# Performance work log

Measured on AMD Instinct MI355X. Metric: run time of the kernel, lower is better.

The kernel has to match this reference:

```python
import jax, jax.numpy as jnp
from jax import lax

D_MODEL = 1024
BATCH = 16
SEQ = 256
DEPTH = 4
DEC_BATCH = 4
DEC_SEQ = 4096
PAST_LEN = 512

GRID_W = 64
D_MIX = D_MODEL
N_DIR = 2
RW_HEADS = 4
RW_HEAD = 64
RW_W = RW_HEADS * RW_HEAD
RW_DECAY_RANK = 64
RW_A_RANK = 64
RW_GATE_RANK = 128
RW_GN_EPS = 64e-5
RW_IN = 3 * RW_W + N_DIR * RW_DECAY_RANK + N_DIR * RW_A_RANK + RW_GATE_RANK
MLA_HEADS = 8
MLA_NOPE = 64
MLA_ROPE = 32
MLA_V = 64
MLA_Q_RANK = 256
MLA_KV_RANK = 128
MLA_SCALE = (MLA_NOPE + MLA_ROPE) ** -0.5
ROPE_BASE = 10000.0
ROPE_AXIS_PAIRS = MLA_ROPE // 4
Q_BLOCK = 128
GM_GROUPS = 4
GM_GROUP_W = 64
GM_W = GM_GROUPS * GM_GROUP_W
CHUNK = 128
N_IN = RW_IN + MLA_Q_RANK + MLA_KV_RANK + MLA_ROPE + 2 * GM_W
D_FF = -(-8 * D_MODEL // (3 * 256)) * 256
ALPHA = (2 * DEPTH) ** 0.25
BETA = (8 * DEPTH) ** -0.25
F32 = jnp.float32


def _layer_norm(x, g, b, eps=1e-5):
    xf = x.astype(F32)
    mu = jnp.mean(xf, -1, keepdims=True)
    var = jnp.mean(jnp.square(xf - mu), -1, keepdims=True)
    return ((xf - mu) * lax.rsqrt(var + eps) * g + b).astype(x.dtype)


def _rms_norm(x, g, eps=1e-6):
    xf = x.astype(F32)
    return (xf * lax.rsqrt(jnp.mean(xf * xf, -1, keepdims=True) + eps) * g).astype(x.dtype)


def _axial_rope_tables(n_tok):
    rows = n_tok // GRID_W
    rr, cc = jnp.meshgrid(jnp.arange(rows), jnp.arange(GRID_W), indexing='ij')
    rr = rr.reshape(-1).astype(F32)
    cc = cc.reshape(-1).astype(F32)
    inv = ROPE_BASE ** (-jnp.arange(ROPE_AXIS_PAIRS, dtype=F32) / ROPE_AXIS_PAIRS)
    ang = jnp.concatenate([rr[:, None] * inv, cc[:, None] * inv], -1)
    return jnp.cos(ang), jnp.sin(ang)


def _apply_rope(x, cos, sin):
    half = x.shape[-1] // 2
    x1 = x[..., :half].astype(F32)
    x2 = x[..., half:].astype(F32)
    return jnp.concatenate([x1 * cos - x2 * sin, x1 * sin + x2 * cos], -1).astype(x.dtype)


def _centred_conv3(z, w):
    zp = jnp.pad(z, ((0, 0), (1, 1), (0, 0)))
    return zp[:, :-2] * w[0] + zp[:, 1:-1] * w[1] + zp[:, 2:] * w[2]


def _adaln(cond, w, b):
    return jnp.einsum('bd,de->be', jax.nn.silu(cond), w) + b


def _split_proj(h, w_in, rw_conv):
    z = jnp.einsum('btd,dn->btn', h, w_in)
    z_rw = _centred_conv3(z[..., :RW_IN], rw_conv)
    o = RW_IN
    zq = z[..., o:o + MLA_Q_RANK]
    o += MLA_Q_RANK
    zkv = z[..., o:o + MLA_KV_RANK]
    o += MLA_KV_RANK
    zkr = z[..., o:o + MLA_ROPE]
    o += MLA_ROPE
    zu = z[..., o:o + GM_W]
    zv = z[..., o + GM_W:o + 2 * GM_W]
    return z_rw, zq, zkv, zkr, zu, zv


def _rwkv7_bidir(z, s0, p):
    B, T, _ = z.shape
    H, N = RW_HEADS, RW_HEAD
    r = z[..., :RW_W]
    k = z[..., RW_W:2 * RW_W]
    v = z[..., 2 * RW_W:3 * RW_W]
    o = 3 * RW_W
    xw = z[..., o:o + N_DIR * RW_DECAY_RANK].reshape(B, T, N_DIR, RW_DECAY_RANK)
    o += N_DIR * RW_DECAY_RANK
    xa = z[..., o:o + N_DIR * RW_A_RANK].reshape(B, T, N_DIR, RW_A_RANK)
    o += N_DIR * RW_A_RANK
    xg = z[..., o:o + RW_GATE_RANK]
    w_log = -jax.nn.softplus(-(p['rw_w0'] + jnp.einsum('btdr,drc->btdc', jnp.tanh(xw), p['rw_w2']))) - 0.5
    decay = jnp.exp(-jnp.exp(w_log.astype(F32)))
    a = jax.nn.sigmoid(p['rw_a0'] + jnp.einsum('btdr,drc->btdc', xa, p['rw_a2']))
    g = jnp.einsum('btr,rc->btc', jax.nn.sigmoid(xg), p['rw_g2'])
    kk = (k * p['rw_kk']).reshape(B, T, H, N).astype(F32)
    kk = kk * lax.rsqrt(jnp.maximum(jnp.sum(kk * kk, -1, keepdims=True), 1e-24))
    k_d = k[:, :, None, :] * (1 + (a - 1) * p['rw_ka'])

    def per_dir(t):
        return jnp.moveaxis(t.reshape(B, T, N_DIR, H, N).astype(F32), 2, 0)

    def shared(t):
        return jnp.broadcast_to(t.reshape(B, T, H, N).astype(F32), (N_DIR, B, T, H, N))

    def time_major(t):
        return jnp.moveaxis(jnp.stack([t[0], t[1][:, ::-1]]), 2, 0)

    xs = tuple(time_major(t) for t in (shared(r), per_dir(decay), per_dir(k_d), shared(v), shared(kk), per_dir(a)))

    def step(S, inp):
        r_t, w_t, k_t, v_t, kk_t, a_t = inp
        s_kk = jnp.einsum('dbhvk,dbhk->dbhv', S, -kk_t)
        S = S * w_t[..., None, :] + s_kk[..., :, None] * (kk_t * a_t)[..., None, :] + v_t[..., :, None] * k_t[..., None, :]
        return S, jnp.einsum('dbhvk,dbhk->dbhv', S, r_t)

    s_fin, out = lax.scan(step, s0.astype(F32), xs)
    out = jnp.moveaxis(out, 0, 2)
    y = out[0] + out[1][:, ::-1]
    mu = jnp.mean(y, -1, keepdims=True)
    var = jnp.mean(jnp.square(y - mu), -1, keepdims=True)
    y = ((y - mu) * lax.rsqrt(var + RW_GN_EPS)).reshape(B, T, RW_W) * p['rw_gn_g'] + p['rw_gn_b']
    rk = jnp.sum(r.reshape(B, T, 1, H, N) * k_d.reshape(B, T, N_DIR, H, N) * p['rw_rk'], axis=(2, 4))[..., None]
    bonus = (rk * v.reshape(B, T, H, N)).reshape(B, T, RW_W).astype(F32)
    return ((y + bonus) * g).astype(z.dtype), s_fin


def _mla_qk(zq, zkv, zkr, p):
    B, T, _ = zq.shape
    q = jnp.einsum('btr,rn->btn', _rms_norm(zq, p['mla_q_norm']), p['mla_q_up'])
    q = q.reshape(B, T, MLA_HEADS, MLA_NOPE + MLA_ROPE)
    ckv = _rms_norm(zkv, p['mla_kv_norm'])
    return q[..., :MLA_NOPE], q[..., MLA_NOPE:], ckv, zkr


def _mla_expand(ckv, kv_up):
    B, T, _ = ckv.shape
    kv = jnp.einsum('btr,rn->btn', ckv, kv_up).reshape(B, T, MLA_HEADS, MLA_NOPE + MLA_V)
    return kv[..., :MLA_NOPE], kv[..., MLA_NOPE:]


def _mla_attend(q_nope, q_rope, k_nope, k_rope, v):
    B, Tq, H, _ = q_nope.shape
    nb = Tq // Q_BLOCK
    qn = jnp.swapaxes(q_nope.reshape(B, nb, Q_BLOCK, H, MLA_NOPE), 0, 1)
    qr = jnp.swapaxes(q_rope.reshape(B, nb, Q_BLOCK, H, MLA_ROPE), 0, 1)

    def block(args):
        qn_i, qr_i = args
        s = jnp.einsum('bqhd,bkhd->bhqk', qn_i, k_nope) + jnp.einsum('bqhr,bkr->bhqk', qr_i, k_rope)
        prob = jax.nn.softmax(s.astype(F32) * MLA_SCALE, axis=-1).astype(v.dtype)
        return jnp.einsum('bhqk,bkhd->bqhd', prob, v)

    o = lax.map(block, (qn, qr))
    return jnp.swapaxes(o, 0, 1).reshape(B, Tq, H * MLA_V)


def _chunk_mlp(zu, zv, p):
    B, T, _ = zu.shape
    u = jax.nn.gelu(zu)
    vf = jax.nn.gelu(zv).reshape(B, T, GM_GROUPS, GM_GROUP_W).astype(F32)
    mu = jnp.mean(vf, -1, keepdims=True)
    var = jnp.mean(jnp.square(vf - mu), -1, keepdims=True)
    vn = ((vf - mu) * lax.rsqrt(var + 1e-5)).reshape(B, T, GM_W) * p['gm_norm_g'] + p['gm_norm_b']
    vc = vn.astype(zu.dtype).reshape(B, T // CHUNK, CHUNK, GM_GROUPS, GM_GROUP_W)
    s = jnp.einsum('gpq,bnqgc->bnpgc', p['gm_ws'], vc) + p['gm_bs'].T[:, :, None]
    return u * s.reshape(B, T, GM_W)


def _swiglu(h, w_in, w_out):
    gu = jnp.einsum('btd,df->btf', h, w_in)
    return jnp.einsum('btf,fd->btd', jax.nn.silu(gu[..., :D_FF]) * gu[..., D_FF:], w_out)


def _trunk_layer(x, mod, p, s0, rope, ctx):
    shift1, scale1, gate1, shift2, scale2, gate2 = jnp.split(mod[:, None, :], 6, axis=-1)
    h = x * (1 + scale1) + shift1
    z_rw, zq, zkv, zkr, zu, zv = _split_proj(h, p['w_in'], p['rw_conv'])
    y_rw, s_fin = _rwkv7_bidir(z_rw, s0, p)
    q_nope, q_rope, ckv, krope = _mla_qk(zq, zkv, zkr, p)
    k_nope, v = _mla_expand(ckv, p['mla_kv_up'])
    k_rope = krope
    if rope is not None:
        cos, sin = rope
        q_rope = _apply_rope(q_rope, cos[:, None, :], sin[:, None, :])
        k_rope = _apply_rope(krope, cos, sin)
    if ctx is not None:
        ckv_c, krope_c = ctx
        k_nope_c, v_c = _mla_expand(ckv_c, p['mla_kv_up'])
        k_nope = jnp.concatenate([k_nope, k_nope_c], 1)
        k_rope = jnp.concatenate([k_rope, krope_c], 1)
        v = jnp.concatenate([v, v_c], 1)
    y_mla = _mla_attend(q_nope, q_rope, k_nope, k_rope, v)
    y_gm = _chunk_mlp(zu, zv, p)
    mix = jnp.einsum('btm,md->btd', jnp.concatenate([y_rw, y_mla, y_gm], -1), p['w_out'])
    x = _layer_norm(ALPHA * x + gate1 * mix, p['ln1_g'], p['ln1_b'])
    ff = _swiglu(x * (1 + scale2) + shift2, p['ffn_w_in'], p['ffn_w_out'])
    x = _layer_norm(ALPHA * x + gate2 * ff, p['ln2_g'], p['ln2_b'])
    return x, ckv, krope, s_fin


def setup_inputs(seed: int = 0) -> dict:
    key = jax.random.key(seed)
    ks = iter(jax.random.split(key, 48))
    L = DEPTH

    def nrm(shape, std):
        return std * jax.random.normal(next(ks), shape, F32)

    def gain(shape):
        return 1.0 + nrm(shape, 0.05)

    return {
        'x_prompt': nrm((BATCH, SEQ, D_MODEL), 1.0),
        'x_sample': nrm((DEC_BATCH, DEC_SEQ, D_MODEL), 1.0),
        'cache_ckv': nrm((DEC_BATCH, L, PAST_LEN, MLA_KV_RANK), 1.0),
        'cache_krope': nrm((DEC_BATCH, L, PAST_LEN, MLA_ROPE), 1.0),
        'state_rwkv': nrm((DEC_BATCH, L, N_DIR, RW_HEADS, RW_HEAD, RW_HEAD), 0.5),
        'c': nrm((DEC_BATCH, D_MODEL), 1.0),
        'c_ctx': nrm((D_MODEL,), 1.0),
        'ada_w': nrm((L, D_MODEL, 6 * D_MODEL), 0.5 * D_MODEL ** -0.5),
        'ada_b': nrm((L, 6 * D_MODEL), 0.02),
        'w_in': nrm((L, D_MODEL, N_IN), D_MODEL ** -0.5),
        'rw_conv': jnp.array([0.25, 0.5, 0.25], F32)[None, :, None] + nrm((L, 3, RW_IN), 0.05),
        'rw_w0': jax.random.uniform(next(ks), (L, N_DIR, RW_W), F32, -6.0, -1.0),
        'rw_w2': nrm((L, N_DIR, RW_DECAY_RANK, RW_W), 0.1 * RW_DECAY_RANK ** -0.5),
        'rw_a0': nrm((L, N_DIR, RW_W), 0.1),
        'rw_a2': nrm((L, N_DIR, RW_A_RANK, RW_W), 0.1 * RW_A_RANK ** -0.5),
        'rw_g2': nrm((L, RW_GATE_RANK, RW_W), RW_GATE_RANK ** -0.5),
        'rw_kk': 0.85 + nrm((L, RW_W), 0.05),
        'rw_ka': gain((L, RW_W)),
# ... rest of the reference not shown
```

## Files before the change

kernel.hip:

```cpp
#include <hip/hip_runtime.h>
#include <hip/hip_cooperative_groups.h>
#include <cstdint>
#include <cstdio>
namespace cg = cooperative_groups;

typedef unsigned short bf16_t;
typedef short bf16x8 __attribute__((ext_vector_type(8)));
typedef float f32x4 __attribute__((ext_vector_type(4)));
typedef float f32x2 __attribute__((ext_vector_type(2)));
typedef float f32x16 __attribute__((ext_vector_type(16)));
typedef unsigned u32x4 __attribute__((ext_vector_type(4)));
typedef unsigned u32x2 __attribute__((ext_vector_type(2)));

#define M_ALL 20480
#define M_CTX 4096
#define DM 1024
#define NIN 2080
#define DFF 2816
#define ALPHA_F 1.6817928305074290f
#define QSCALE (0.10206207261596575f * 1.4426950408889634f)
#define LAS __attribute__((address_space(3)))
#ifndef DUP_P2
#define DUP_P2 1
#endif
// ... 431 lines not shown
                for (int i = 0; i < 8; ++i) o[i] = tanhf_(o[i]);
            } else if (c >= 1024) {
#pragma unroll
                for (int i = 0; i < 8; ++i) o[i] = sigmoidf_(o[i]);
            }
            u32x4 w; w.x = pack2(o[0], o[1]); w.y = pack2(o[2], o[3]); w.z = pack2(o[4], o[5]); w.w = pack2(o[6], o[7]);
            const int tl = tg * 16 + tt;
            if (c < 768) *(u32x4*)(p.RKV + (size_t)row * 768 + c) = w;
            else if (c < 896) *(u32x4*)(XW + tl * 136 + (c - 768)) = w;
            else if (c < 1024) *(u32x4*)(XA + tl * 136 + (c - 896)) = w;
            else *(u32x4*)(XG + tl * 136 + (c - 1024)) = w;
            prev = cur; cur = nxt;
        }
    }
    __syncthreads();
#pragma unroll 1
    for (int mh = 0; mh < 10; ++mh) {
        const int mat = mh >> 1, nh = mh & 1;
        const int d = mat & 1; const bf16_t* As; const bf16_t* Bw; int kofs, nks, ldw;
        if (mat < 2) { As = XW; Bw = p.W2t + d * 256 * 64; kofs = d * 64; nks = 2; ldw = 64; }
        else if (mat < 4) { As = XA; Bw = p.A2t + d * 256 * 64; kofs = d * 64; nks = 2; ldw = 64; }
        else { As = XG; Bw = p.G2t; kofs = 0; nks = 4; ldw = 128; }
        f32x4 acc[4][2];
#pragma unroll
        for (int m = 0; m < 4; ++m)
#pragma unroll
            for (int n = 0; n < 2; ++n) acc[m][n] = (f32x4){0.f, 0.f, 0.f, 0.f};
#pragma unroll 1
        for (int ks = 0; ks < nks; ++ks) {
            bf16x8 af[4], bfr[2];
#pragma unroll
            for (int m = 0; m < 4; ++m) af[m] = *(const bf16x8*)(As + (m * 16 + fr) * 136 + kofs + ks * 32 + fq * 8);
#pragma unroll
            for (int n = 0; n < 2; ++n) bfr[n] = *(const bf16x8*)(Bw + (size_t)(wid * 64 + nh * 32 + n * 16 + fr) * ldw + ks * 32 + fq * 8);
#pragma unroll
            for (int m = 0; m < 4; ++m)
#pragma unroll
                for (int n = 0; n < 2; ++n) acc[m][n] = __builtin_amdgcn_mfma_f32_16x16x32_bf16(af[m], bfr[n], acc[m][n], 0, 0, 0);
        }
#pragma unroll
        for (int n = 0; n < 2; ++n) {
            const int c = wid * 64 + nh * 32 + n * 16 + fr;
            float bias = 0.f; if (mat < 2) bias = p.rw_w0[(l * 2 + d) * 256 + c]; else if (mat < 4) bias = p.rw_a0[(l * 2 + d) * 256 + c];
            bf16_t* dst; float mul;
            if (mat < 2) { dst = p.Ee + ((size_t)d * M_ALL + R0) * 256 + c; mul = 0.6065306597126334f; }
            else if (mat < 4) { dst = p.Aa + ((size_t)d * M_ALL + R0) * 256 + c; mul = 1.0f; }
            else { dst = p.Gg + (size_t)R0 * 256 + c; mul = 1.0f; }
#pragma unroll
            for (int m = 0; m < 4; ++m)
#pragma unroll
                for (int j = 0; j < 4; ++j) {
                    const float x = acc[m][n][j] + bias;
                    dst[(size_t)(m * 16 + fq * 4 + j) * 256] = f2bf(mat < 4 ? mul * sigmoidf_(x) : x);
                }
        }
    }
    __syncthreads();
}
__device__ __forceinline__ void rowscale128(const bf16_t* Z, int R0, int zoff, int ncols, float eps, float* rs) {
    const int tid = opaque_tid(); const int r = tid >> 1, half = tid & 1; const int per = ncols >> 1;
    const bf16_t* zp = Z + (size_t)(R0 + r) * NIN + zoff + half * per;
    float ss = 0.f;
    for (int i = 0; i < per; i += 8) { const u32x4 w = *(const u32x4*)(zp + i);
#pragma unroll
        for (int q = 0; q < 4; ++q) { const float a = lo_bf(w[q]), b = hi_bf(w[q]); ss += a * a + b * b; } }
    ss = dpp_add<0xB1>(ss);
    if (half == 0) rs[r] = rsqrtf(ss / (float)ncols + eps);
}
__device__ __forceinline__ void small_unit(const P& p, int l, int u) {
    const int tid = opaque_tid(), sub = tid >> 5, li = tid & 31;
    if (u < 2560) {
        const int row = u * 8 + sub; const bf16_t* zr = p.Z + (size_t)row * NIN;
        const u32x2 w = *(const u32x2*)(zr + ZKV + li * 4);
        const float z0 = lo_bf(w.x), z1 = hi_bf(w.x), z2 = lo_bf(w.y), z3 = hi_bf(w.y);
        float ss = z0 * z0 + z1 * z1 + z2 * z2 + z3 * z3; ss = red16(ss); ss += __shfl_xor(ss, 16);
        const float rsv = rsqrtf(ss * (1.0f / 128.0f) + 1e-6f);
        const float x1 = bf2f(zr[ZKR + (li & 15)]), x2 = bf2f(zr[ZKR + 16 + (li & 15)]);
        float val;
        if (row < M_CTX) {
            const int b = row >> 8, t = row & 255; const size_t o = ((size_t)(b * 4 + l) * 256 + t);
            const f32x4 g = *(const f32x4*)(p.kv_norm + l * 128 + li * 4);
            *(f32x4*)(p.out + 20971520 + o * 128 + li * 4) = (f32x4){z0 * rsv * g[0], z1 * rsv * g[1], z2 * rsv * g[2], z3 * rsv * g[3]};
            val = li < 16 ? x1 : x2;
            p.out[20971520 + 2097152 + o * 32 + li] = val;
        } else {
            const int t = (row - M_CTX) & 4095; const float cv = p.ropeC[t * 16 + (li & 15)], sv = p.ropeS[t * 16 + (li & 15)];
            val = li < 16 ? x1 * cv - x2 * sv : x1 * sv + x2 * cv;
        }
        const bf16_t bv = f2bf(val);
#pragma unroll
        for (int h = 0; h < 8; ++h) p.Kb[(size_t)row * 768 + h * 96 + 64 + li] = bv;
    } else {
        const int r = (u - 2560) * 8 + sub; const int b = r >> 9, t = r & 511;
        const bf16_t bv = f2bf(p.cache_krope[((size_t)(b * 4 + l) * 512 + t) * 32 + li]);
#pragma unroll
        for (int h = 0; h < 8; ++h) p.Kc[(size_t)r * 768 + h * 96 + 64 + li] = bv;
    }
}
__device__ __forceinline__ void gmlp_unit(const P& p, int l, int u, char* smem) {
    const int tid = opaque_tid(), lane = tid & 63, wid = tid >> 6, fr = lane & 15, fq = lane >> 4;
    const int R0 = (u >> 2) * 128, g = u & 3;
    bf16_t* VnT = (bf16_t*)smem;
    {
        const int tok = tid >> 1, half = tid & 1; const bf16_t* zp = p.Z + (size_t)(R0 + tok) * NIN + ZV + g * 64 + half * 32;
        float x[32];
#pragma unroll
        for (int i = 0; i < 4; ++i) { const u32x4 w = *(const u32x4*)(zp + i * 8);
#pragma unroll
            for (int q = 0; q < 4; ++q) { x[i * 8 + 2 * q] = geluf_(lo_bf(w[q])); x[i * 8 + 2 * q + 1] = geluf_(hi_bf(w[q])); } }
        float s = 0.f;
#pragma unroll
        for (int i = 0; i < 32; ++i) s += x[i];
        s = dpp_add<0xB1>(s); const float mu = s * (1.0f / 64.0f);
        float q2 = 0.f;
#pragma unroll
        for (int i = 0; i < 32; ++i) { const float d = x[i] - mu; q2 += d * d; }
        q2 = dpp_add<0xB1>(q2); const float rstd = rsqrtf(q2 * (1.0f / 64.0f) + 1e-5f);
        const float* gg = p.gm_g + l * 256 + g * 64 + half * 32; const float* gb = p.gm_b + l * 256 + g * 64 + half * 32;
#pragma unroll
        for (int i = 0; i < 32; ++i) VnT[(half * 32 + i) * 136 + tok] = f2bf((x[i] - mu) * rstd * gg[i] + gb[i]);
    }
    __syncthreads();
    f32x4 acc[2][4];
#pragma unroll
    for (int m = 0; m < 2; ++m)
#pragma unroll
        for (int n = 0; n < 4; ++n) acc[m][n] = (f32x4){0.f, 0.f, 0.f, 0.f};
    const bf16_t* Wg = p.WsB + g * 128 * 128;
#pragma unroll
    for (int ks = 0; ks < 4; ++ks) {
        bf16x8 af[2], bfr[4];
#pragma unroll
        for (int m = 0; m < 2; ++m) af[m] = *(const bf16x8*)(Wg + (wid * 32 + m * 16 + fr) * 128 + ks * 32 + fq * 8);
#pragma unroll
        for (int n = 0; n < 4; ++n) bfr[n] = *(const bf16x8*)(VnT + (n * 16 + fr) * 136 + ks * 32 + fq * 8);
#pragma unroll
        for (int m = 0; m < 2; ++m)
#pragma unroll
            for (int n = 0; n < 4; ++n) acc[m][n] = __builtin_amdgcn_mfma_f32_16x16x32_bf16(af[m], bfr[n], acc[m][n], 0, 0, 0);
    }
#pragma unroll
    for (int m = 0; m < 2; ++m)
#pragma unroll
        for (int j = 0; j < 4; ++j) {
            const int pp = wid * 32 + m * 16 + fq * 4 + j; const float bs = p.gm_bs[l * 512 + g * 128 + pp];
#pragma unroll
            for (int n = 0; n < 4; ++n) { const int c = n * 16 + fr;
                const float uu = geluf_(bf2f(p.Z[(size_t)(R0 + pp) * NIN + ZU + g * 64 + c]));
                p.hbmix[(size_t)(R0 + pp) * DM + 768 + g * 64 + c] = f2bf(uu * (acc[m][n][j] + bs)); }
        }
    __syncthreads();
}

__device__ __forceinline__ void scan_unit(const P& p, int l, int u, char* smem) {
    const int tid = opaque_tid(), lane = tid & 63, wid = tid >> 6;
    int b, T, row0; const bool lat = u < 128;
    if (lat) { b = u >> 5; T = 4096; row0 = M_CTX + b * 4096; } else { b = (u - 128) >> 5; T = 256; row0 = b * 256; }
    const int h = (u >> 3) & 3, d = (u >> 2) & 1, rsl = u & 3;
    float* W = (float*)smem; float* NKK = W + 2048; float* KKA = NKK + 2048; float* KD = KKA + 2048; float* RR = KD + 2048; float* VS = RR + 2048; float* OUTP = VS + 512;
    const int rl = lane >> 4, kq = lane & 15; const int r16 = wid * 4 + rl; const int row = rsl * 16 + r16;
    f32x4 S = (f32x4){0.f, 0.f, 0.f, 0.f};
    const size_t stoff = ((((size_t)b * 4 + l) * 2 + d) * 4 + h) * 4096 + row * 64 + kq * 4;
    if (lat) S = *(const f32x4*)(p.state_rwkv + stoff);
    const int tok = tid >> 3, cg8 = tid & 7;
    float kkp[8], kap[8];
#pragma unroll
    for (int i = 0; i < 8; ++i) { kkp[i] = p.rw_kk[l * 256 + h * 64 + cg8 * 8 + i]; kap[i] = p.rw_ka[l * 256 + h * 64 + cg8 * 8 + i]; }
    const int nch = T >> 5;
    u32x4 r8, k8, e8, a8, v8;
    int grow, grow_prev = 0; f32x2 oreg = (f32x2){0.f, 0.f};
    {
        const int sidx = tok; const int t = d ? T - 1 - sidx : sidx; grow = row0 + t;
        r8 = *(const u32x4*)(p.RKV + (size_t)grow * 768 + h * 64 + cg8 * 8);
        k8 = *(const u32x4*)(p.RKV + (size_t)grow * 768 + 256 + h * 64 + cg8 * 8);
        v8 = *(const u32x4*)(p.RKV + (size_t)grow * 768 + 512 + h * 64 + rsl * 16 + (cg8 & 1) * 8);
        e8 = *(const u32x4*)(p.Ee + ((size_t)d * M_ALL + grow) * 256 + h * 64 + cg8 * 8);
        a8 = *(const u32x4*)(p.Aa + ((size_t)d * M_ALL + grow) * 256 + h * 64 + cg8 * 8);
    }
    for (int ch = 0; ch < nch; ++ch) {
        {
            float kf[8], kkv[8], rf[8], ef[8], af[8];
#pragma unroll
            for (int q = 0; q < 4; ++q) { kf[2 * q] = lo_bf(k8[q]); kf[2 * q + 1] = hi_bf(k8[q]); rf[2 * q] = lo_bf(r8[q]); rf[2 * q + 1] = hi_bf(r8[q]);
                ef[2 * q] = lo_bf(e8[q]); ef[2 * q + 1] = hi_bf(e8[q]); af[2 * q] = lo_bf(a8[q]); af[2 * q + 1] = hi_bf(a8[q]); }
            float ss = 0.f;
#pragma unroll
            for (int i = 0; i < 8; ++i) { kkv[i] = kf[i] * kkp[i]; ss += kkv[i] * kkv[i]; }
            ss = red8(ss);
            const float inv = rsqrtf(fmaxf(ss, 1e-24f));
            f32x4 o0, o1; const int base = tok * 64 + cg8 * 8;
#pragma unroll
            for (int i = 0; i < 4; ++i) { o0[i] = __expf(-ef[i]); o1[i] = __expf(-ef[4 + i]); }
            *(f32x4*)(W + base) = o0; *(f32x4*)(W + base + 4) = o1;
#pragma unroll
            for (int i = 0; i < 4; ++i) { o0[i] = -kkv[i] * inv; o1[i] = -kkv[4 + i] * inv; }
            *(f32x4*)(NKK + base) = o0; *(f32x4*)(NKK + base + 4) = o1;
#pragma unroll
            for (int i = 0; i < 4; ++i) { o0[i] = kkv[i] * inv * af[i]; o1[i] = kkv[4 + i] * inv * af[4 + i]; }
            *(f32x4*)(KKA + base) = o0; *(f32x4*)(KKA + base + 4) = o1;
#pragma unroll
            for (int i = 0; i < 4; ++i) { o0[i] = kf[i] * (1.0f + (af[i] - 1.0f) * kap[i]); o1[i] = kf[4 + i] * (1.0f + (af[4 + i] - 1.0f) * kap[4 + i]); }
            *(f32x4*)(KD + base) = o0; *(f32x4*)(KD + base + 4) = o1;
#pragma unroll
            for (int i = 0; i < 4; ++i) { o0[i] = rf[i]; o1[i] = rf[4 + i]; }
            *(f32x4*)(RR + base) = o0; *(f32x4*)(RR + base + 4) = o1;
            if (cg8 < 2) {
#pragma unroll
                for (int q = 0; q < 4; ++q) { VS[tok * 16 + cg8 * 8 + 2 * q] = lo_bf(v8[q]); VS[tok * 16 + cg8 * 8 + 2 * q + 1] = hi_bf(v8[q]); }
            }
        }
        __syncthreads();
        if (ch > 0) *(f32x2*)(p.ydir + ((size_t)d * M_ALL + grow_prev) * 256 + h * 64 + rsl * 16 + cg8 * 2) = oreg;
        grow_prev = grow;
        if (ch + 1 < nch) {
            const int sidx = (ch + 1) * 32 + tok; const int t = d ? T - 1 - sidx : sidx; grow = row0 + t;
            r8 = *(const u32x4*)(p.RKV + (size_t)grow * 768 + h * 64 + cg8 * 8);
            k8 = *(const u32x4*)(p.RKV + (size_t)grow * 768 + 256 + h * 64 + cg8 * 8);
            v8 = *(const u32x4*)(p.RKV + (size_t)grow * 768 + 512 + h * 64 + rsl * 16 + (cg8 & 1) * 8);
            e8 = *(const u32x4*)(p.Ee + ((size_t)d * M_ALL + grow) * 256 + h * 64 + cg8 * 8);
            a8 = *(const u32x4*)(p.Aa + ((size_t)d * M_ALL + grow) * 256 + h * 64 + cg8 * 8);
        }
        {
            const float* Wq = W + kq * 4; const float* NKq = NKK + kq * 4; const float* KAq = KKA + kq * 4; const float* KDq = KD + kq * 4; const float* RRq = RR + kq * 4; const float* VSq = VS + r16;
            float* OPq = OUTP + r16 * 16 + kq;
            f32x4 wv[4], nkv[4], kav[4], kdv[4], rrv[4]; float vv[4];
#define SCAN_LD(slot, st) do { wv[slot] = *(const f32x4*)(Wq + (st) * 64); nkv[slot] = *(const f32x4*)(NKq + (st) * 64); kav[slot] = *(const f32x4*)(KAq + (st) * 64); \
        kdv[slot] = *(const f32x4*)(KDq + (st) * 64); rrv[slot] = *(const f32x4*)(RRq + (st) * 64); vv[slot] = VSq[(st) * 16]; } while (0)
            __builtin_amdgcn_s_setprio(3);
            SCAN_LD(0, 0); SCAN_LD(1, 1); SCAN_LD(2, 2);
#pragma unroll
            for (int s = 0; s < 32; ++s) {
                if (s + 3 < 32) SCAN_LD((s + 3) & 3, s + 3);
                const f32x4 w = wv[s & 3], nk = nkv[s & 3], ka = kav[s & 3], kd = kdv[s & 3], rr = rrv[s & 3]; const float v = vv[s & 3];
                float pd = fmaf(S[1], nk[1], S[0] * nk[0]) + fmaf(S[3], nk[3], S[2] * nk[2]);
                pd = red16(pd);
#pragma unroll
                for (int i = 0; i < 4; ++i) S[i] = fmaf(S[i], w[i], fmaf(pd, ka[i], v * kd[i]));
                OPq[s * 256] = fmaf(S[1], rr[1], S[0] * rr[0]) + fmaf(S[3], rr[3], S[2] * rr[2]);
            }
        }
        __builtin_amdgcn_s_setprio(0);
        __syncthreads();
        {
            const float* op = OUTP + (tok * 16 + cg8 * 2) * 16;
            f32x4 a0 = *(const f32x4*)(op), a1 = *(const f32x4*)(op + 4), a2 = *(const f32x4*)(op + 8), a3 = *(const f32x4*)(op + 12);
            f32x4 b0 = *(const f32x4*)(op + 16), b1 = *(const f32x4*)(op + 20), b2 = *(const f32x4*)(op + 24), b3 = *(const f32x4*)(op + 28);
            a0 = (a0 + a1) + (a2 + a3); b0 = (b0 + b1) + (b2 + b3);
            oreg = (f32x2){(a0[0] + a0[1]) + (a0[2] + a0[3]), (b0[0] + b0[1]) + (b0[2] + b0[3])};
        }
    }
    *(f32x2*)(p.ydir + ((size_t)d * M_ALL + grow_prev) * 256 + h * 64 + rsl * 16 + cg8 * 2) = oreg;
    if (!lat) *(f32x4*)(p.out + 20971520 + 2097152 + 524288 + stoff) = S;
    __syncthreads();
}

#define KS_STRIDE 104
#define VS_STRIDE 72
#define KS_BYTES (64 * KS_STRIDE * 2)
#define ATT_STAGE (KS_BYTES + 64 * VS_STRIDE * 2)
__device__ __forceinline__ void attn_unit(const P& p, int u, char* smem) {
    const int tid = opaque_tid(), lane = tid & 63, wid = tid >> 6, q = lane & 31, hf = lane >> 5;
    int b, h, qt, qrow0, krow0, nown, ntot, Tv; size_t vbase, vcbase = 0; int kcrow0 = 0;
    if (u < 1024) { b = u >> 8; h = (u >> 5) & 7; qt = u & 31; krow0 = M_CTX + b * 4096; qrow0 = krow0 + qt * 128; nown = 64; ntot = 72; Tv = 4096;
        vbase = 2097152 + (size_t)(b * 8 + h) * 64 * 4096; kcrow0 = b * 512; vcbase = (size_t)(b * 8 + h) * 64 * 512; }
    else { const int v = u - 1024; b = v >> 4; h = (v >> 1) & 7; qt = v & 1; krow0 = b * 256; qrow0 = krow0 + qt * 128; nown = 4; ntot = 4; Tv = 256; vbase = (size_t)(b * 8 + h) * 64 * 256; }
    bf16x8 qf[6];
    { const bf16_t* qp = p.Qb + (size_t)(qrow0 + wid * 32 + q) * 768 + h * 96 + hf * 8;
#pragma unroll
      for (int ks = 0; ks < 6; ++ks) qf[ks] = *(const bf16x8*)(qp + ks * 16); }
    f32x16 oT[2];
#pragma unroll
    for (int i = 0; i < 16; ++i) { oT[0][i] = 0.f; oT[1][i] = 0.f; }
    float mrun = -1e30f, lrun = 0.f;
    u32x4 rk[3], rv[2];
    int krow[3], kc[3];
#pragma unroll
    for (int i = 0; i < 3; ++i) { const int c = tid + 256 * i; krow[i] = c / 12; kc[i] = c % 12; }
    const int vdv0 = tid >> 3, vkc = tid & 7;
#define ATT_LOAD(kt) do { const bf16_t* kptr; const bf16_t* vptr; int vstr; \
        if ((kt) < nown) { kptr = p.Kb + (size_t)(krow0 + (kt) * 64) * 768 + h * 96; vptr = p.Vt + vbase + (kt) * 64; vstr = Tv; } \
        else { kptr = p.Kc + (size_t)(kcrow0 + ((kt) - nown) * 64) * 768 + h * 96; vptr = p.Vtc + vcbase + ((kt) - nown) * 64; vstr = 512; } \
        _Pragma("unroll") for (int i = 0; i < 3; ++i) rk[i] = *(const u32x4*)(kptr + (size_t)krow[i] * 768 + kc[i] * 8); \
        _Pragma("unroll") for (int i = 0; i < 2; ++i) rv[i] = *(const u32x4*)(vptr + (size_t)(vdv0 + 32 * i) * vstr + vkc * 8); } while (0)
#define ATT_STORE(buf) do { char* Ks_ = smem + (buf) * ATT_STAGE; char* Vs_ = Ks_ + KS_BYTES; \
        _Pragma("unroll") for (int i = 0; i < 3; ++i) *(u32x4*)(Ks_ + (krow[i] * KS_STRIDE + kc[i] * 8) * 2) = rk[i]; \
        _Pragma("unroll") for (int i = 0; i < 2; ++i) *(u32x4*)(Vs_ + ((vdv0 + 32 * i) * VS_STRIDE + vkc * 8) * 2) = rv[i]; } while (0)
    ATT_LOAD(0); ATT_STORE(0);
    __syncthreads();
    for (int kt = 0; kt < ntot; ++kt) {
        const bool more = kt + 1 < ntot;
        if (more) ATT_LOAD(kt + 1);
        const char* Ks = smem + (kt & 1) * ATT_STAGE; const char* Vs = Ks + KS_BYTES;
        f32x16 sT[2];
#pragma unroll
        for (int i = 0; i < 16; ++i) { sT[0][i] = 0.f; sT[1][i] = 0.f; }
#pragma unroll
        for (int kb = 0; kb < 2; ++kb)
#pragma unroll
            for (int ks = 0; ks < 6; ++ks) { const bf16x8 kf = *(const bf16x8*)(Ks + ((kb * 32 + q) * KS_STRIDE + ks * 16 + hf * 8) * 2);
                sT[kb] = __builtin_amdgcn_mfma_f32_32x32x16_bf16(kf, qf[ks], sT[kb], 0, 0, 0); }
        float mx = sT[0][0];
#pragma unroll
        for (int i = 1; i < 16; ++i) mx = fmaxf(mx, sT[0][i]);
#pragma unroll
        for (int i = 0; i < 16; ++i) mx = fmaxf(mx, sT[1][i]);
        mx = fmaxf(mx, __shfl_xor(mx, 32));
        const float mnew = fmaxf(mrun, mx); const float alpha = __builtin_amdgcn_exp2f(mrun - mnew); const bool resc = __any(mnew > mrun); mrun = mnew;
        float psum = 0.f; bf16x8 pf[2][2];
#pragma unroll
        for (int kb = 0; kb < 2; ++kb)
#pragma unroll
            for (int s = 0; s < 2; ++s) { float e[8];
#pragma unroll
                for (int j = 0; j < 8; ++j) { e[j] = __builtin_amdgcn_exp2f(sT[kb][8 * s + j] - mnew); psum += e[j]; }
                u32x4 w; w.x = pack2(e[0], e[1]); w.y = pack2(e[2], e[3]); w.z = pack2(e[4], e[5]); w.w = pack2(e[6], e[7]);
                pf[kb][s] = __builtin_bit_cast(bf16x8, w); }
        lrun = lrun * alpha + psum;
        if (resc) {
#pragma unroll
            for (int i = 0; i < 16; ++i) { oT[0][i] *= alpha; oT[1][i] *= alpha; }
        }
#pragma unroll
        for (int kb = 0; kb < 2; ++kb)
#pragma unroll
            for (int s = 0; s < 2; ++s)
#pragma unroll
                for (int db = 0; db < 2; ++db) {
                    const char* vp = Vs + ((db * 32 + q) * VS_STRIDE + kb * 32 + 16 * s + 4 * hf) * 2;
                    const u32x2 lo = *(const u32x2*)vp, hi = *(const u32x2*)(vp + 16);
                    const u32x4 w = (u32x4){lo.x, lo.y, hi.x, hi.y};
                    oT[db] = __builtin_amdgcn_mfma_f32_32x32x16_bf16(__builtin_bit_cast(bf16x8, w), pf[kb][s], oT[db], 0, 0, 0);
                }
        if (more) ATT_STORE((kt + 1) & 1);
        __syncthreads();
    }
    const float lt = lrun + __shfl_xor(lrun, 32); const float inv = 1.0f / lt;
    bf16_t* op = p.hbmix + (size_t)(qrow0 + wid * 32 + q) * DM + 256 + h * 64;
#pragma unroll
    for (int db = 0; db < 2; ++db)
#pragma unroll
        for (int g = 0; g < 4; ++g) { u32x2 w; w.x = pack2(oT[db][4 * g] * inv, oT[db][4 * g + 1] * inv); w.y = pack2(oT[db][4 * g + 2] * inv, oT[db][4 * g + 3] * inv);
            *(u32x2*)(op + db * 32 + 8 * g + 4 * hf) = w; }
}

__device__ __forceinline__ void rwcomb_phase(const P& p, int l) {
    const int tid = opaque_tid(), lane = tid & 63, wid = tid >> 6; const int c = lane * 4;
    const f32x4 gng = *(const f32x4*)(p.rw_gn_g + l * 256 + c), gnb = *(const f32x4*)(p.rw_gn_b + l * 256 + c), kap = *(const f32x4*)(p.rw_ka + l * 256 + c), rkp = *(const f32x4*)(p.rw_rk + l * 256 + c);
    for (int row = blockIdx.x * 4 + wid; row < M_ALL; row += gridDim.x * 4) {
        const f32x4 y0 = *(const f32x4*)(p.ydir + (size_t)row * 256 + c), y1 = *(const f32x4*)(p.ydir + ((size_t)M_ALL + row) * 256 + c);
        f32x4 y = y0 + y1;
        float s = (y[0] + y[1]) + (y[2] + y[3]); s = red16(s); const float mu = s * (1.0f / 64.0f);
        const f32x4 dd = y - mu; float q2 = (dd[0] * dd[0] + dd[1] * dd[1]) + (dd[2] * dd[2] + dd[3] * dd[3]); q2 = red16(q2);
        const float rstd = rsqrtf(q2 * (1.0f / 64.0f) + 64e-5f);
        const f32x4 yn = dd * rstd * gng + gnb;
        const u32x2 rw = *(const u32x2*)(p.RKV + (size_t)row * 768 + c), kw = *(const u32x2*)(p.RKV + (size_t)row * 768 + 256 + c), vw = *(const u32x2*)(p.RKV + (size_t)row * 768 + 512 + c);
        const u32x2 a0w = *(const u32x2*)(p.Aa + (size_t)row * 256 + c), a1w = *(const u32x2*)(p.Aa + ((size_t)M_ALL + row) * 256 + c), gw = *(const u32x2*)(p.Gg + (size_t)row * 256 + c);
        const f32x4 r = (f32x4){lo_bf(rw.x), hi_bf(rw.x), lo_bf(rw.y), hi_bf(rw.y)}, k = (f32x4){lo_bf(kw.x), hi_bf(kw.x), lo_bf(kw.y), hi_bf(kw.y)}, v = (f32x4){lo_bf(vw.x), hi_bf(vw.x), lo_bf(vw.y), hi_bf(vw.y)};
        const f32x4 a0 = (f32x4){lo_bf(a0w.x), hi_bf(a0w.x), lo_bf(a0w.y), hi_bf(a0w.y)}, a1 = (f32x4){lo_bf(a1w.x), hi_bf(a1w.x), lo_bf(a1w.y), hi_bf(a1w.y)}, gt = (f32x4){lo_bf(gw.x), hi_bf(gw.x), lo_bf(gw.y), hi_bf(gw.y)};
        const f32x4 kds = k * (1.0f + (a0 - 1.0f) * kap) + k * (1.0f + (a1 - 1.0f) * kap);
        const f32x4 t4 = r * kds * rkp; float rk = (t4[0] + t4[1]) + (t4[2] + t4[3]); rk = red16(rk);
        const f32x4 o = (yn + rk * v) * gt;
        u32x2 w; w.x = pack2(o[0], o[1]); w.y = pack2(o[2], o[3]);
        *(u32x2*)(p.hbmix + (size_t)row * DM + c) = w;
    }
}


__device__ __forceinline__ bool xcd_tile(int i, int TT, int NT, int& mt, int& nt) {
    const int per = TT >> 3; if (i >= per) return false;
    const int t = (blockIdx.x & 7) * per + i; const int band = t / (8 * NT), rem = t - band * 8 * NT;
    nt = rem >> 3; mt = band * 8 + (rem & 7); return true;
}
__global__ void __launch_bounds__(256, 2) mega(Args a_unused) {
    extern __shared__ __attribute__((aligned(16))) char smem[];
    __shared__ uint4 xbw; __shared__ int s_unit;
    kargp_t kp = (kargp_t)__builtin_amdgcn_kernarg_segment_ptr();
    const int tid = threadIdx.x; const int G = gridDim.x;
    if (tid == 0) xbw = make_uint4(0u, 0u, 0u, 0u);
    __syncthreads();
    XcdBarrier xb;
    { const P p = getP(kp); xb = xcd_barrier_post(p.bar, (volatile LAS unsigned*)&xbw); }
    for (int u = blockIdx.x; u < 384 + NCONV + 272; u += G) {
        if (u < 384) { const P p = getP(kp); ada_unit(p, u, smem); } else if (u < 384 + NCONV) { const P p = getP(kp); conv_unit(p, 0, u - 384, smem); } else { const P p = getP(kp); misc0_unit(p, u - 384 - NCONV); }
    }
    cg::this_grid().sync();
    { const P p = getP(kp); ln_phase(p, 0, 0); }
    xcd_barrier(xb);
    float* rs = (float*)(smem + RS_OFF);
#pragma unroll 1
    for (int l = 0; l < 4; ++l) {
        for (int i = blockIdx.x >> 3; ; i += G >> 3) { int mt, nt; if (!xcd_tile(i, 160 * 17, 17, mt, nt)) break; const P p = getP(kp);
            EpiZ e{p.Z, mt * 128, nt * 128};
            gemm128(p.hbmix + (size_t)mt * 128 * DM, DM, p.WtIn + (size_t)nt * 128 * DM, DM, DM, smem, e); }
        xcd_barrier(xb);
        for (int rep2 = 0; rep2 < DUP_P2; ++rep2) {
        for (;;) {
            { const P pc = getP(kp); if (tid == 0) s_unit = atomicAdd(&pc.ctr[l * 4 + 0 + 2 * rep2], 1); }
            __syncthreads(); int u = s_unit; __syncthreads();
            if (u >= 320 + 960 + 1408 + 2816 + 640) break;
            if (u < 320) { const P p = getP(kp); rwprep_unit(p, l, u, smem); continue; }
            u -= 320;
            if (u < 960) { const P p = getP(kp); const int mt = u / 6, nt = u % 6;
                rowscale128(p.Z, mt * 128, ZQ, 256, 1e-6f, rs);
                EpiQ e{p.Qb, rs, p.ropeC, p.ropeS, mt * 128, nt * 128};
                gemm128(p.Z + (size_t)mt * 128 * NIN + ZQ, NIN, p.WtQ + (size_t)nt * 128 * 256, 256, 256, smem, e); __syncthreads(); continue; }
            u -= 960;
            if (u < 1280) { const P p = getP(kp); const int mt = u >> 3, nt = u & 7; const int R0 = mt * 128; const bool latr = R0 >= M_CTX;
                rowscale128(p.Z, R0, ZKV, 128, 1e-6f, rs);
                EpiKV e{latr ? p.Kb + (size_t)M_CTX * 768 : p.Kb, p.Vt, rs, latr ? R0 - M_CTX : R0, nt * 128, latr ? 12 : 8, latr ? (size_t)2097152 : (size_t)0};
                gemm128(p.Z + (size_t)R0 * NIN + ZKV, NIN, p.WtKVn + (size_t)nt * 128 * 128, 128, 128, smem, e); __syncthreads(); continue; }
            u -= 1280;
            if (u < 128) { const P p = getP(kp); const int mt = u >> 3, nt = u & 7;
                EpiKV e{p.Kc, p.Vtc, nullptr, mt * 128, nt * 128, 9, (size_t)0};
                gemm128(p.CkvB + ((size_t)l * 2048 + mt * 128) * 128, 128, p.WtKV + (size_t)nt * 128 * 128, 128, 128, smem, e); continue; }
            u -= 128;
            if (u < 2816) { const P p = getP(kp); small_unit(p, l, u); continue; }
            u -= 2816;
            { const P p = getP(kp); gmlp_unit(p, l, u, smem); }
        }
        xcd_barrier(xb);
        }
        for (int rep3 = 0; rep3 < DUP_P3; ++rep3) {
        for (;;) {
            { const P pc = getP(kp); if (tid == 0) s_unit = atomicAdd(&pc.ctr[l * 4 + 1 + 2 * rep3], 1); }
            __syncthreads(); int u = s_unit; __syncthreads();
            if (u >= 640 + 1280) break;
#ifdef PROBE_SCAN_ONLY
            if (rep3 == 1 && u >= 640) break;
#endif
#ifdef PROBE_ATTN_ONLY
            if (rep3 == 1 && u < 640) continue;
#endif
            if (u < 640) { const P p = getP(kp); scan_unit(p, l, u, smem); } else { const P p = getP(kp); attn_unit(p, u - 640, smem); }
        }
        xcd_barrier(xb);
        }
        { const P p = getP(kp); rwcomb_phase(p, l); }
        xcd_barrier(xb);
        for (int i = blockIdx.x >> 3; ; i += G >> 3) { int mt, nt; if (!xcd_tile(i, 160 * 8, 8, mt, nt)) break; const P p = getP(kp);
            EpiRes e{p.out, p.mod + ((size_t)l * 5 + modrow_of(mt * 128)) * 6144 + 2048, mt * 128, nt * 128};
            gemm128(p.hbmix + (size_t)mt * 128 * DM, DM, p.WtOut + (size_t)nt * 128 * DM, DM, DM, smem, e); }
        xcd_barrier(xb);
        { const P p = getP(kp); ln_phase(p, l, 1); }
        xcd_barrier(xb);
        for (int rep5 = 0; rep5 < DUP_P5; ++rep5)
        for (int i = blockIdx.x >> 3; ; i += G >> 3) { int mt, nt; if (!xcd_tile(i, 160 * 44, 44, mt, nt)) break; const P p = getP(kp);
            EpiSwi e{p.hidden, mt * 128, nt * 128};
            gemm128(p.hbmix + (size_t)mt * 128 * DM, DM, p.WtF1 + (size_t)nt * 128 * DM, DM, DM, smem, e); }
        xcd_barrier(xb);
        for (int i = blockIdx.x >> 3; ; i += G >> 3) { int mt, nt; if (!xcd_tile(i, 160 * 8, 8, mt, nt)) break; const P p = getP(kp);
            EpiRes e{p.out, p.mod + ((size_t)l * 5 + modrow_of(mt * 128)) * 6144 + 5120, mt * 128, nt * 128};
            gemm128(p.hidden + (size_t)mt * 128 * DFF, DFF, p.WtF2 + (size_t)nt * 128 * DFF, DFF, DFF, smem, e); }
        xcd_barrier(xb);
        { const P p = getP(kp); ln_phase(p, l, 2); }
        if (l < 3) { for (int u = blockIdx.x; u < NCONV; u += G) { const P p = getP(kp); conv_unit(p, l + 1, u, smem); } }
        xcd_barrier(xb);
    }
}

extern "C" void kernel_launch(void* const* d_in, const int* in_sizes, int n_in, void* d_out, int out_size, void* d_ws, size_t ws_size, hipStream_t stream) {
    static int grid_blocks = 0;
    if (!grid_blocks) {
        int dev = 0, cus = 0, per_cu = 0;
        (void)hipGetDevice(&dev);
        (void)hipDeviceGetAttribute(&cus, hipDeviceAttributeMultiprocessorCount, dev);
        (void)hipFuncSetAttribute((const void*)mega, hipFuncAttributeMaxDynamicSharedMemorySize, SMEM_BYTES);
        (void)hipOccupancyMaxActiveBlocksPerMultiprocessor(&per_cu, (const void*)mega, 256, SMEM_BYTES);
        if (per_cu > 2) per_cu = 2;
        if (per_cu < 1) per_cu = 1;
        grid_blocks = (cus * per_cu) & ~7;
    }
    if (WS_TOTAL > ws_size) { fprintf(stderr, "kernel_launch: workspace too small: need %zu have %zu\n", (size_t)WS_TOTAL, ws_size); return; }
    Args a{};
    for (int i = 0; i < 36; ++i) a.in[i] = (const float*)d_in[i];
    a.out = (float*)d_out; a.ws = (char*)d_ws;
    (void)hipMemsetAsync((char*)d_ws + OFF_BAR, 0, 16384 + 4096, stream);
    void* args[] = {&a};
    hipError_t e = hipLaunchCooperativeKernel((const void*)mega, dim3(grid_blocks), dim3(256), args, SMEM_BYTES, stream);
    if (e != hipSuccess) fprintf(stderr, "cooperative launch failed: %s (grid %d)\n", hipGetErrorString(e), grid_blocks);
}
```

Before: 8.036 ms.

## Split RWKV scan rows into 8 slices with 2 state columns per lane

The RWKV scan work unit now covers 8 state rows instead of 16, so there are twice as many scan units (1280 instead of 640). Each lane holds 2 state columns instead of 4, and the row reduction adds a permlane16 swap step. This raises parallelism and shortens the serial per-unit chain on the scan critical path. In exchange, every unit recomputes the shared per-token preprocessing (exp, normalisation, LDS staging), so that redundant work doubles, and each lane writes scalar outputs instead of pairs.

```diff
diff --git a/kernel.hip b/kernel.hip
--- a/kernel.hip
+++ b/kernel.hip
@@ -607,28 +607,34 @@
     __syncthreads();
 }
 
+__device__ __forceinline__ float swap16_add(float x) {
+    auto r = __builtin_amdgcn_permlane16_swap(__float_as_uint(x), __float_as_uint(x), false, false);
+    return __uint_as_float(r[0]) + __uint_as_float(r[1]);
+}
+#define NSCAN_LAT 256
+#define NSCAN (256 + 1024)
 __device__ __forceinline__ void scan_unit(const P& p, int l, int u, char* smem) {
     const int tid = opaque_tid(), lane = tid & 63, wid = tid >> 6;
-    int b, T, row0; const bool lat = u < 128;
-    if (lat) { b = u >> 5; T = 4096; row0 = M_CTX + b * 4096; } else { b = (u - 128) >> 5; T = 256; row0 = b * 256; }
-    const int h = (u >> 3) & 3, d = (u >> 2) & 1, rsl = u & 3;
-    float* W = (float*)smem; float* NKK = W + 2048; float* KKA = NKK + 2048; float* KD = KKA + 2048; float* RR = KD + 2048; float* VS = RR + 2048; float* OUTP = VS + 512;
-    const int rl = lane >> 4, kq = lane & 15; const int r16 = wid * 4 + rl; const int row = rsl * 16 + r16;
-    f32x4 S = (f32x4){0.f, 0.f, 0.f, 0.f};
-    const size_t stoff = ((((size_t)b * 4 + l) * 2 + d) * 4 + h) * 4096 + row * 64 + kq * 4;
-    if (lat) S = *(const f32x4*)(p.state_rwkv + stoff);
+    int b, T, row0; const bool lat = u < NSCAN_LAT;
+    if (lat) { b = u >> 6; T = 4096; row0 = M_CTX + b * 4096; } else { b = (u - NSCAN_LAT) >> 6; T = 256; row0 = b * 256; }
+    const int h = (u >> 4) & 3, d = (u >> 3) & 1, rsl = u & 7;
+    float* W = (float*)smem; float* NKK = W + 2048; float* KKA = NKK + 2048; float* KD = KKA + 2048; float* RR = KD + 2048; float* VS = RR + 2048; float* OUTP = VS + 256;
+    const int rl = lane >> 5, kq = lane & 31; const int r8 = wid * 2 + rl; const int row = rsl * 8 + r8;
+    f32x2 S = (f32x2){0.f, 0.f};
+    const size_t stoff = ((((size_t)b * 4 + l) * 2 + d) * 4 + h) * 4096 + row * 64 + kq * 2;
+    if (lat) S = *(const f32x2*)(p.state_rwkv + stoff);
     const int tok = tid >> 3, cg8 = tid & 7;
     float kkp[8], kap[8];
 #pragma unroll
     for (int i = 0; i < 8; ++i) { kkp[i] = p.rw_kk[l * 256 + h * 64 + cg8 * 8 + i]; kap[i] = p.rw_ka[l * 256 + h * 64 + cg8 * 8 + i]; }
     const int nch = T >> 5;
-    u32x4 r8, k8, e8, a8, v8;
-    int grow, grow_prev = 0; f32x2 oreg = (f32x2){0.f, 0.f};
+    u32x4 r8v, k8, e8, a8, v8;
+    int grow, grow_prev = 0; float oreg = 0.f;
     {
         const int sidx = tok; const int t = d ? T - 1 - sidx : sidx; grow = row0 + t;
-        r8 = *(const u32x4*)(p.RKV + (size_t)grow * 768 + h * 64 + cg8 * 8);
+        r8v = *(const u32x4*)(p.RKV + (size_t)grow * 768 + h * 64 + cg8 * 8);
         k8 = *(const u32x4*)(p.RKV + (size_t)grow * 768 + 256 + h * 64 + cg8 * 8);
-        v8 = *(const u32x4*)(p.RKV + (size_t)grow * 768 + 512 + h * 64 + rsl * 16 + (cg8 & 1) * 8);
+        v8 = *(const u32x4*)(p.RKV + (size_t)grow * 768 + 512 + h * 64 + rsl * 8);
         e8 = *(const u32x4*)(p.Ee + ((size_t)d * M_ALL + grow) * 256 + h * 64 + cg8 * 8);
         a8 = *(const u32x4*)(p.Aa + ((size_t)d * M_ALL + grow) * 256 + h * 64 + cg8 * 8);
     }
@@ -636,7 +642,7 @@
         {
             float kf[8], kkv[8], rf[8], ef[8], af[8];
 #pragma unroll
-            for (int q = 0; q < 4; ++q) { kf[2 * q] = lo_bf(k8[q]); kf[2 * q + 1] = hi_bf(k8[q]); rf[2 * q] = lo_bf(r8[q]); rf[2 * q + 1] = hi_bf(r8[q]);
+            for (int q = 0; q < 4; ++q) { kf[2 * q] = lo_bf(k8[q]); kf[2 * q + 1] = hi_bf(k8[q]); rf[2 * q] = lo_bf(r8v[q]); rf[2 * q + 1] = hi_bf(r8v[q]);
                 ef[2 * q] = lo_bf(e8[q]); ef[2 * q + 1] = hi_bf(e8[q]); af[2 * q] = lo_bf(a8[q]); af[2 * q + 1] = hi_bf(a8[q]); }
             float ss = 0.f;
 #pragma unroll
@@ -659,53 +665,53 @@
 #pragma unroll
             for (int i = 0; i < 4; ++i) { o0[i] = rf[i]; o1[i] = rf[4 + i]; }
             *(f32x4*)(RR + base) = o0; *(f32x4*)(RR + base + 4) = o1;
-            if (cg8 < 2) {
-#pragma unroll
-                for (int q = 0; q < 4; ++q) { VS[tok * 16 + cg8 * 8 + 2 * q] = lo_bf(v8[q]); VS[tok * 16 + cg8 * 8 + 2 * q + 1] = hi_bf(v8[q]); }
+            if (cg8 == 0) {
+#pragma unroll
+                for (int q = 0; q < 4; ++q) { VS[tok * 8 + 2 * q] = lo_bf(v8[q]); VS[tok * 8 + 2 * q + 1] = hi_bf(v8[q]); }
             }
         }
         __syncthreads();
-        if (ch > 0) *(f32x2*)(p.ydir + ((size_t)d * M_ALL + grow_prev) * 256 + h * 64 + rsl * 16 + cg8 * 2) = oreg;
+        if (ch > 0) p.ydir[((size_t)d * M_ALL + grow_prev) * 256 + h * 64 + rsl * 8 + cg8] = oreg;
         grow_prev = grow;
         if (ch + 1 < nch) {
             const int sidx = (ch + 1) * 32 + tok; const int t = d ? T - 1 - sidx : sidx; grow = row0 + t;
-            r8 = *(const u32x4*)(p.RKV + (size_t)grow * 768 + h * 64 + cg8 * 8);
+            r8v = *(const u32x4*)(p.RKV + (size_t)grow * 768 + h * 64 + cg8 * 8);
             k8 = *(const u32x4*)(p.RKV + (size_t)grow * 768 + 256 + h * 64 + cg8 * 8);
-            v8 = *(const u32x4*)(p.RKV + (size_t)grow * 768 + 512 + h * 64 + rsl * 16 + (cg8 & 1) * 8);
+            v8 = *(const u32x4*)(p.RKV + (size_t)grow * 768 + 512 + h * 64 + rsl * 8);
             e8 = *(const u32x4*)(p.Ee + ((size_t)d * M_ALL + grow) * 256 + h * 64 + cg8 * 8);
             a8 = *(const u32x4*)(p.Aa + ((size_t)d * M_ALL + grow) * 256 + h * 64 + cg8 * 8);
         }
         {
-            const float* Wq = W + kq * 4; const float* NKq = NKK + kq * 4; const float* KAq = KKA + kq * 4; const float* KDq = KD + kq * 4; const float* RRq = RR + kq * 4; const float* VSq = VS + r16;
-            float* OPq = OUTP + r16 * 16 + kq;
-            f32x4 wv[4], nkv[4], kav[4], kdv[4], rrv[4]; float vv[4];
-#define SCAN_LD(slot, st) do { wv[slot] = *(const f32x4*)(Wq + (st) * 64); nkv[slot] = *(const f32x4*)(NKq + (st) * 64); kav[slot] = *(const f32x4*)(KAq + (st) * 64); \
-        kdv[slot] = *(const f32x4*)(KDq + (st) * 64); rrv[slot] = *(const f32x4*)(RRq + (st) * 64); vv[slot] = VSq[(st) * 16]; } while (0)
+            const float* Wq = W + kq * 2; const float* NKq = NKK + kq * 2; const float* KAq = KKA + kq * 2; const float* KDq = KD + kq * 2; const float* RRq = RR + kq * 2; const float* VSq = VS + r8;
+            float* OPq = OUTP + r8 * 32 + kq;
+            f32x2 wv[4], nkv[4], kav[4], kdv[4], rrv[4]; float vv[4];
+#define SCAN_LD(slot, st) do { wv[slot] = *(const f32x2*)(Wq + (st) * 64); nkv[slot] = *(const f32x2*)(NKq + (st) * 64); kav[slot] = *(const f32x2*)(KAq + (st) * 64); \
+        kdv[slot] = *(const f32x2*)(KDq + (st) * 64); rrv[slot] = *(const f32x2*)(RRq + (st) * 64); vv[slot] = VSq[(st) * 8]; } while (0)
             __builtin_amdgcn_s_setprio(3);
             SCAN_LD(0, 0); SCAN_LD(1, 1); SCAN_LD(2, 2);
 #pragma unroll
             for (int s = 0; s < 32; ++s) {
                 if (s + 3 < 32) SCAN_LD((s + 3) & 3, s + 3);
-                const f32x4 w = wv[s & 3], nk = nkv[s & 3], ka = kav[s & 3], kd = kdv[s & 3], rr = rrv[s & 3]; const float v = vv[s & 3];
-                float pd = fmaf(S[1], nk[1], S[0] * nk[0]) + fmaf(S[3], nk[3], S[2] * nk[2]);
-                pd = red16(pd);
-#pragma unroll
-                for (int i = 0; i < 4; ++i) S[i] = fmaf(S[i], w[i], fmaf(pd, ka[i], v * kd[i]));
-                OPq[s * 256] = fmaf(S[1], rr[1], S[0] * rr[0]) + fmaf(S[3], rr[3], S[2] * rr[2]);
+                const f32x2 w = wv[s & 3], nk = nkv[s & 3], ka = kav[s & 3], kd = kdv[s & 3], rr = rrv[s & 3]; const float v = vv[s & 3];
+                float pd = fmaf(S[1], nk[1], S[0] * nk[0]);
+                pd = red16(pd); pd = swap16_add(pd);
+                S[0] = fmaf(S[0], w[0], fmaf(pd, ka[0], v * kd[0]));
+                S[1] = fmaf(S[1], w[1], fmaf(pd, ka[1], v * kd[1]));
+                OPq[s * 256] = fmaf(S[1], rr[1], S[0] * rr[0]);
             }
-        }
-        __builtin_amdgcn_s_setprio(0);
+            __builtin_amdgcn_s_setprio(0);
+        }
         __syncthreads();
         {
-            const float* op = OUTP + (tok * 16 + cg8 * 2) * 16;
+            const float* op = OUTP + (tok * 8 + cg8) * 32;
             f32x4 a0 = *(const f32x4*)(op), a1 = *(const f32x4*)(op + 4), a2 = *(const f32x4*)(op + 8), a3 = *(const f32x4*)(op + 12);
             f32x4 b0 = *(const f32x4*)(op + 16), b1 = *(const f32x4*)(op + 20), b2 = *(const f32x4*)(op + 24), b3 = *(const f32x4*)(op + 28);
-            a0 = (a0 + a1) + (a2 + a3); b0 = (b0 + b1) + (b2 + b3);
-            oreg = (f32x2){(a0[0] + a0[1]) + (a0[2] + a0[3]), (b0[0] + b0[1]) + (b0[2] + b0[3])};
-        }
-    }
-    *(f32x2*)(p.ydir + ((size_t)d * M_ALL + grow_prev) * 256 + h * 64 + rsl * 16 + cg8 * 2) = oreg;
-    if (!lat) *(f32x4*)(p.out + 20971520 + 2097152 + 524288 + stoff) = S;
+            a0 = ((a0 + a1) + (a2 + a3)) + ((b0 + b1) + (b2 + b3));
+            oreg = (a0[0] + a0[1]) + (a0[2] + a0[3]);
+        }
+    }
+    p.ydir[((size_t)d * M_ALL + grow_prev) * 256 + h * 64 + rsl * 8 + cg8] = oreg;
+    if (!lat) *(f32x2*)(p.out + 20971520 + 2097152 + 524288 + stoff) = S;
     __syncthreads();
 }
 
@@ -879,14 +885,14 @@
         for (;;) {
             { const P pc = getP(kp); if (tid == 0) s_unit = atomicAdd(&pc.ctr[l * 4 + 1 + 2 * rep3], 1); }
             __syncthreads(); int u = s_unit; __syncthreads();
-            if (u >= 640 + 1280) break;
+            if (u >= NSCAN + 1280) break;
 #ifdef PROBE_SCAN_ONLY
-            if (rep3 == 1 && u >= 640) break;
+            if (rep3 == 1 && u >= NSCAN) break;
 #endif
 #ifdef PROBE_ATTN_ONLY
-            if (rep3 == 1 && u < 640) continue;
+            if (rep3 == 1 && u < NSCAN) continue;
 #endif
-            if (u < 640) { const P p = getP(kp); scan_unit(p, l, u, smem); } else { const P p = getP(kp); attn_unit(p, u - 640, smem); }
+            if (u < NSCAN) { const P p = getP(kp); scan_unit(p, l, u, smem); } else { const P p = getP(kp); attn_unit(p, u - NSCAN, smem); }
         }
         xcd_barrier(xb);
         }
```

New measurement: 7.832 ms. 1.03x faster.
